# Kernel tuning notes

Measured on AMD Instinct MI355X. Metric: run time of the kernel, lower is better.

## Reference

```python
import jax
import jax.numpy as jnp
from jax import lax
import numpy as np

D_MODEL = 1024
BATCH = 32
SEQ = 256
DEPTH = 2
DEC_BATCH = 2
DEC_SEQ = 1024
PAST_LEN = 256

GRID_W = 64
EPS = 1e-6
N_MOD = 6
SSD_HEADDIM = 64
SSD_HEADS = D_MODEL // SSD_HEADDIM
SSD_INNER = SSD_HEADS * SSD_HEADDIM
SSD_GROUPS = 2
SSD_STATE = 128
SSD_CONV_W = 3
SSD_CHUNK = 128
SSD_XBC = SSD_INNER + 2 * SSD_GROUPS * SSD_STATE
SC_WIDTH = D_MODEL
SC_CONV_W = 3
MIX0_IN = SSD_INNER + SSD_XBC + 2 * SSD_HEADS + 3 * SC_WIDTH
MIX0_OUT = SSD_INNER + SC_WIDTH
NA_HEAD_DIM = 64
NA_HEADS = D_MODEL // NA_HEAD_DIM
NA_INNER = NA_HEADS * NA_HEAD_DIM
NA_KH = 8
NA_KW = 16
Q_BLOCK = 128
D_FF = ((8 * D_MODEL // 3 + 255) // 256) * 256
FFN_CONV_W = 3
N_SSD_LAYERS = (DEPTH + 1) // 2
N_NA_LAYERS = DEPTH // 2


def rmsnorm(x, g):
    xf = x.astype(jnp.float32)
    y = xf * lax.rsqrt(jnp.mean(xf * xf, axis=-1, keepdims=True) + EPS)
    return (y * g.astype(jnp.float32)).astype(x.dtype)


def dwconv(x, w):
    k, ch = w.shape
    pl = (k - 1) // 2
    return lax.conv_general_dilated(x, w[:, None, :].astype(x.dtype), window_strides=(1,),
                                    padding=[(pl, k - 1 - pl)], dimension_numbers=('NWC', 'WIO', 'NWC'),
                                    feature_group_count=ch)


def ssd_scan(x, dt, a, bm, cm, h0):
    b, l, h, p = x.shape
    nc = l // SSD_CHUNK

    def chunks(t):
        return t.reshape((b, nc, SSD_CHUNK) + t.shape[2:])

    xd = chunks(x * dt[..., None])
    bm, cm = chunks(bm), chunks(cm)
    a_cs = jnp.cumsum(jnp.moveaxis(chunks(dt * a), -1, 1), axis=-1)
    causal = jnp.tril(jnp.ones((SSD_CHUNK, SSD_CHUNK), dtype=bool))
    seg = a_cs[..., :, None] - a_cs[..., None, :]
    decay = jnp.where(causal, jnp.exp(jnp.where(causal, seg, 0.0)), 0.0)
    cb = jnp.einsum('bclhn,bcshn->bhcls', cm, bm) * decay
    y = jnp.einsum('bhcls,bcshp->bclhp', cb, xd)
    to_end = jnp.exp(a_cs[..., -1:] - a_cs)
    st = jnp.einsum('bclhn,bhcl,bclhp->bchpn', bm, to_end, xd)
    chunk_decay = jnp.exp(a_cs[..., -1])

    def step(hc, inp):
        s_c, d_c = inp
        return hc * d_c[..., None, None] + s_c, hc

    h_final, h_in = lax.scan(step, h0, (jnp.moveaxis(st, 1, 0), jnp.moveaxis(chunk_decay, -1, 0)))
    y = y + jnp.einsum('bclhn,cbhpn,bhcl->bclhp', cm, h_in, jnp.exp(a_cs))
    return y.reshape(b, l, h, p), h_final


def ssd_mixer(z, xbc, dt_raw, conv_w, conv_b, dt_bias, a_log, d_skip, norm_g, h0):
    b, l, _ = z.shape
    xbc = jax.nn.silu(dwconv(xbc, conv_w) + conv_b).astype(jnp.float32)
    xs, bm, cm = jnp.split(xbc, [SSD_INNER, SSD_INNER + SSD_GROUPS * SSD_STATE], axis=-1)
    xs = xs.reshape(b, l, SSD_HEADS, SSD_HEADDIM)
    rep = SSD_HEADS // SSD_GROUPS
    bm = jnp.repeat(bm.reshape(b, l, SSD_GROUPS, SSD_STATE), rep, axis=2)
    cm = jnp.repeat(cm.reshape(b, l, SSD_GROUPS, SSD_STATE), rep, axis=2)
    dt = jax.nn.softplus(dt_raw.astype(jnp.float32).reshape(b, l, 2, SSD_HEADS) + dt_bias.astype(jnp.float32))
    a = -jnp.exp(a_log.astype(jnp.float32))
    h0 = h0.astype(jnp.float32)
    y_f, s_f = ssd_scan(xs, dt[:, :, 0], a[0], bm, cm, h0[:, 0])

    def flip(t):
        return jnp.flip(t, axis=1)

    y_b, s_b = ssd_scan(flip(xs), flip(dt[:, :, 1]), a[1], flip(bm), flip(cm), h0[:, 1])
    y = y_f + flip(y_b) + xs * jnp.sum(d_skip.astype(jnp.float32), axis=0)[:, None]
    y = y.reshape(b, l, SSD_INNER) * jax.nn.silu(z.astype(jnp.float32))
    y = rmsnorm(y, norm_g).astype(z.dtype)
    return y, jnp.stack([s_f, s_b], axis=1)


def mixer_ssd_conv(h, P, e, h0):
    u = h @ P['ssd_w_in'][e]
    s1 = SSD_INNER
    s2 = s1 + SSD_XBC
    s3 = s2 + 2 * SSD_HEADS
    s4 = s3 + SC_WIDTH
    s5 = s4 + SC_WIDTH
    z, xbc, dt_raw, bg, cg, xin = jnp.split(u, [s1, s2, s3, s4, s5], axis=-1)
    y_a, states = ssd_mixer(z, xbc, dt_raw, P['ssd_conv_w'][e], P['ssd_conv_b'][e], P['ssd_dt_bias'][e],
                            P['ssd_a_log'][e], P['ssd_d'][e], P['ssd_norm_g'][e], h0)
    y_b = bg * dwconv(cg * xin, P['sc_conv_w'][e])
    return jnp.concatenate([y_a, y_b], axis=-1) @ P['mix0_w_out'][e], states


def split_heads(t, b, l):
    return t.reshape(b, l, NA_HEADS, NA_HEAD_DIM)


def dense_context_attention(q, k, v):
    b, s, h, d = q.shape
    qb = jnp.moveaxis(q.reshape(b, s // Q_BLOCK, Q_BLOCK, h, d), 1, 0)

    def one_block(qi):
        sc = jnp.einsum('bqhd,bkhd->bhqk', qi, k).astype(jnp.float32) * (d ** -0.5)
        p = jax.nn.softmax(sc, axis=-1).astype(v.dtype)
        return jnp.einsum('bhqk,bkhd->bqhd', p, v)

    o = lax.map(one_block, qb)
    return jnp.moveaxis(o, 0, 1).reshape(b, s, h * d)


def na_context(h, P, o):
    b, s, _ = h.shape
    q, k, v = [split_heads(t, b, s) for t in jnp.split(h @ P['na_w_qkv'][o], 3, axis=-1)]
    y = dense_context_attention(q, k, v)
    return y @ P['na_w_out'][o], k, v


def na_latent(h, P, o, k_ctx, v_ctx):
    b, l, _ = h.shape
    rows = l // GRID_W
    kh = min(NA_KH, rows)
    nb = GRID_W // NA_KW
    span = 2 * NA_KW
    q, k, v = [split_heads(t, b, l) for t in jnp.split(h @ P['na_w_qkv'][o], 3, axis=-1)]
    r = np.arange(rows)
    row_idx = np.clip(r - kh // 2, 0, rows - kh)[:, None] + np.arange(kh)
    qcol = np.arange(GRID_W).reshape(nb, NA_KW)
    col_idx = np.clip(np.arange(nb) * NA_KW - NA_KW // 2, 0, GRID_W - span)[:, None] + np.arange(span)
    col_start = np.clip(qcol - NA_KW // 2, 0, GRID_W - NA_KW)
    col_ok = (col_idx[:, None, :] >= col_start[:, :, None]) & (col_idx[:, None, :] < col_start[:, :, None] + NA_KW)
    dr = row_idx - r[:, None] + NA_KH - 1
    dc = np.clip(col_idx[:, None, :] - qcol[:, :, None] + NA_KW - 1, 0, 2 * NA_KW - 2)
    rpb = P['na_rpb'][o].astype(jnp.float32)
    bias = rpb[:, dr[:, None, None, :, None], dc[None, :, :, None, :]]
    bias = jnp.where(col_ok[None, None, :, :, None, :], bias, -jnp.inf)
    bias = jnp.moveaxis(bias, 0, 2).reshape(rows, nb, NA_HEADS, NA_KW, kh * span)
    kg = k.reshape(b, rows, GRID_W, NA_HEADS, NA_HEAD_DIM)
    vg = v.reshape(b, rows, GRID_W, NA_HEADS, NA_HEAD_DIM)
    ri = row_idx[:, None, :, None]
    ci = col_idx[None, :, None, :]
    n_loc = kh * span
    k_loc = kg[:, ri, ci].reshape(b, rows, nb, n_loc, NA_HEADS, NA_HEAD_DIM)
    v_loc = vg[:, ri, ci].reshape(b, rows, nb, n_loc, NA_HEADS, NA_HEAD_DIM)
    qb = q.reshape(b, rows, nb, NA_KW, NA_HEADS, NA_HEAD_DIM)
    scale = NA_HEAD_DIM ** -0.5
    s_loc = jnp.einsum('brjqhd,brjkhd->brjhqk', qb, k_loc).astype(jnp.float32) * scale + bias
    s_ctx = jnp.einsum('brjqhd,bshd->brjhqs', qb, k_ctx).astype(jnp.float32) * scale
    p = jax.nn.softmax(jnp.concatenate([s_loc, s_ctx], axis=-1), axis=-1).astype(v.dtype)
    out = (jnp.einsum('brjhqk,brjkhd->brjqhd', p[..., :n_loc], v_loc)
           + jnp.einsum('brjhqs,bshd->brjqhd', p[..., n_loc:], v_ctx))
    return out.reshape(b, l, NA_INNER) @ P['na_w_out'][o]


def conv_ffn(h, P, i):
    g = dwconv(h @ P['ffn_w_gate'][i], P['ffn_conv_w'][i])
    u = h @ P['ffn_w_up'][i]
    return (jax.nn.gelu(g) * u) @ P['ffn_w_down'][i]


def run_stream(x, cvec, P, is_ctx, state_ssd, cache_k, cache_v):
    new_ssd, new_k, new_v = [], [], []
    b = x.shape[0]
    for i in range(DEPTH):
        m = jax.nn.silu(cvec) @ P['ada_w'][i] + P['ada_b'][i]
        sh1, sc1, g1, sh2, sc2, g2 = jnp.split(m[:, None, :].astype(x.dtype), N_MOD, axis=-1)
        h = rmsnorm(x, P['norm_mix_g'][i]) * (1 + sc1) + sh1
        if i % 2 == 0:
            e = i // 2
            if is_ctx:
                h0 = jnp.zeros((b, 2, SSD_HEADS, SSD_HEADDIM, SSD_STATE), jnp.float32)
            else:
                h0 = state_ssd[:, e]
            y, st = mixer_ssd_conv(h, P, e, h0)
            new_ssd.append(st.astype(x.dtype))
        else:
            o = i // 2
            if is_ctx:
                y, k, v = na_context(h, P, o)
                new_k.append(k)
                new_v.append(v)
            else:
                y = na_latent(h, P, o, cache_k[:, o], cache_v[:, o])
        x = x + g1 * y
        h = rmsnorm(x, P['norm_ffn_g'][i]) * (1 + sc2) + sh2
        x = x + g2 * conv_ffn(h, P, i)
    return rmsnorm(x, P['final_norm_g']), new_ssd, new_k, new_v


def setup_inputs(seed: int = 0) -> dict:
    key = jax.random.key(seed)
    ks = iter(jax.random.split(key, 40))

    def nrm(shape, s):
        return jax.random.normal(next(ks), shape, jnp.float32) * s

    dt0 = jnp.exp(jax.random.uniform(next(ks), (N_SSD_LAYERS, 2, SSD_HEADS), jnp.float32,
                                     np.log(1e-3), np.log(1e-1)))
    return {
        'x_prompt': nrm((BATCH, SEQ, D_MODEL), 1.0),
        'x_sample': nrm((DEC_BATCH, DEC_SEQ, D_MODEL), 1.0),
        'state_ssd': nrm((DEC_BATCH, N_SSD_LAYERS, 2, SSD_HEADS, SSD_HEADDIM, SSD_STATE), 0.5),
        'cache_k': nrm((DEC_BATCH, N_NA_LAYERS, PAST_LEN, NA_HEADS, NA_HEAD_DIM), 1.0),
        'cache_v': nrm((DEC_BATCH, N_NA_LAYERS, PAST_LEN, NA_HEADS, NA_HEAD_DIM), 1.0),
        'c': nrm((DEC_BATCH, D_MODEL), 1.0),
        'c_ctx': nrm((D_MODEL,), 1.0),
        'ada_w': nrm((DEPTH, D_MODEL, N_MOD * D_MODEL), 0.5 * D_MODEL ** -0.5),
        'ada_b': nrm((DEPTH, N_MOD * D_MODEL), 0.01),
        'norm_mix_g': 1.0 + nrm((DEPTH, D_MODEL), 0.02),
        'norm_ffn_g': 1.0 + nrm((DEPTH, D_MODEL), 0.02),
        'ssd_w_in': nrm((N_SSD_LAYERS, D_MODEL, MIX0_IN), D_MODEL ** -0.5),
        'ssd_conv_w': nrm((N_SSD_LAYERS, SSD_CONV_W, SSD_XBC), SSD_CONV_W ** -0.5),
# ... rest of the reference not shown
```

## Files before the change

kernel.hip:

```cpp
#include <hip/hip_runtime.h>
#include <hip/hip_cooperative_groups.h>
#include <cstdio>
#include <cstdint>
namespace cg = cooperative_groups;

#define LAS __attribute__((address_space(3)))
typedef unsigned short bf16_t;
typedef short bf16x8 __attribute__((ext_vector_type(8)));
typedef float f32x4 __attribute__((ext_vector_type(4)));
typedef float f32x2 __attribute__((ext_vector_type(2)));
typedef unsigned u32x4 __attribute__((ext_vector_type(4)));
typedef unsigned u32x2 __attribute__((ext_vector_type(2)));

constexpr int D = 1024, T_CTX = 8192, T_LAT = 2048, T = 10240;
constexpr int NIN_SRC = 5664, NIN = 5888, NGU = 5632, DFF = 2816, NQKV = 3072;
constexpr int NTHREADS = 512, NWAVES = 8;
constexpr int LDS_BYTES = 147456;

constexpr size_t WS_BAR = 0;
constexpr size_t WS_MOD = 16384;
constexpr size_t WS_WIN = 262144;
constexpr size_t WS_WMO = WS_WIN + (size_t)NIN * 1024 * 2;
constexpr size_t WS_WGU0 = WS_WMO + (size_t)1024 * 2048 * 2;
constexpr size_t WS_WGU1 = WS_WGU0 + (size_t)NGU * 1024 * 2;
constexpr size_t WS_WDN0 = WS_WGU1 + (size_t)NGU * 1024 * 2;
constexpr size_t WS_WDN1 = WS_WDN0 + (size_t)1024 * DFF * 2;
constexpr size_t WS_WQKV = WS_WDN1 + (size_t)1024 * DFF * 2;
constexpr size_t WS_WNAO = WS_WQKV + (size_t)NQKV * 1024 * 2;
constexpr size_t WS_R1 = 62914560;
static_assert(WS_WNAO + (size_t)1024 * 1024 * 2 <= WS_R1, "weights overflow");
constexpr size_t WS_Z = WS_R1;
constexpr size_t WS_XR = WS_Z + (size_t)T * 1024 * 2;
constexpr size_t WS_BCX = WS_XR + (size_t)T * 1536 * 2;
constexpr size_t WS_GU = WS_R1;
constexpr size_t WS_QKV = WS_R1;
constexpr size_t WS_YB = WS_XR;
constexpr size_t WS_YPART = WS_XR + (size_t)T * 1024 * 4;
static_assert(WS_YPART + (size_t)T * 1024 * 4 <= WS_BCX + (size_t)T * 3072 * 2, "SSD partials overflow R1");
constexpr size_t WS_R2 = WS_R1 + (size_t)T * 5632 * 2;
constexpr size_t WS_XC = WS_R2;
constexpr size_t WS_YCAT = WS_XC + (size_t)T * 1536 * 2;
constexpr size_t WS_H = WS_R2;
constexpr size_t WS_ACT = WS_R1;
constexpr size_t WS_ATT = WS_R2;
constexpr size_t WS_DTRAW = WS_YCAT + (size_t)T * 2048 * 2;
constexpr size_t WS_DT = WS_DTRAW + (size_t)T * 32 * 4;
constexpr size_t WS_HALO = WS_DT + (size_t)T * 32 * 4;
constexpr size_t WS_END = WS_HALO + (size_t)12 * 2816 * 4;
static_assert(WS_END <= 268435456ull, "workspace over 256 MiB");

constexpr size_t OUT_Y = 0, OUT_STATE = 10485760, OUT_K = 18874368, OUT_V = 27262976;

__device__ __forceinline__ unsigned f2bf(float f) { unsigned u = __builtin_bit_cast(unsigned, f); return (u + 0x7fffu + ((u >> 16) & 1u)) >> 16; }
__device__ __forceinline__ unsigned pk2(float lo, float hi) { unsigned r; asm("v_cvt_pk_bf16_f32 %0, %1, %2" : "=v"(r) : "v"(lo), "v"(hi)); return r; }
__device__ __forceinline__ float bflo(unsigned w) { return __builtin_bit_cast(float, w << 16); }
__device__ __forceinline__ float bfhi(unsigned w) { return __builtin_bit_cast(float, w & 0xffff0000u); }
__device__ __forceinline__ float bf1(bf16_t h) { return __builtin_bit_cast(float, ((unsigned)h) << 16); }
__device__ __forceinline__ float wave_sum(float v) {
#pragma unroll
    for (int o = 1; o < 64; o <<= 1) v += __shfl_xor(v, o);
    return v;
}
__device__ __forceinline__ float silu_f(float x) { return x * __builtin_amdgcn_rcpf(1.f + __builtin_amdgcn_exp2f(-1.4426950409f * x)); }
__device__ __forceinline__ float gelu_fast(float x) { const float t = x * (1.5957691216f + 0.0713548163f * x * x); return x * __builtin_amdgcn_rcpf(1.f + __builtin_amdgcn_exp2f(-1.4426950409f * t)); }
__device__ __forceinline__ float gelu_tanh_f(float x) {
    const float u = 0.7978845608028654f * (x + 0.044715f * x * x * x);
    const float e = __expf(-2.f * fabsf(u)); float th = (1.f - e) / (1.f + e); th = u < 0.f ? -th : th;
    return 0.5f * x * (1.f + th);
}
#define LDS_BARRIER() do { asm volatile("s_waitcnt lgkmcnt(0)" ::: "memory"); __builtin_amdgcn_s_barrier(); asm volatile("" ::: "memory"); } while (0)
#define MFMA16(a, b, c) __builtin_amdgcn_mfma_f32_16x16x32_bf16((a), (b), (c), 0, 0, 0)

namespace pg8 {
constexpr int BM = 256, BK = 64, HALF = 128, HTB = HALF * BK * 2, STAGE_BYTES = 8 * HTB, NXCD = 8, WGM = 8;
__host__ __device__ __forceinline__ int lds_byte(int r, int c) { const int st = (r >> 4) * 2 + (c >> 5), rr = r & 15, cc = c & 31, ob = rr * 64 + cc * 2; return st * 1024 + (ob ^ (((ob >> 9) & 1) << 5)); }
__host__ __device__ __forceinline__ void stage_rc(int b, int& R, int& C) { const int st = b / 1024, sb = b % 1024, swz = sb ^ (((sb >> 9) & 1) << 5); R = (st >> 1) * 16 + swz / 64; C = (st & 1) * 32 + (swz % 64) / 2; }
__host__ __device__ __forceinline__ int perm32(int rho) { const int n = rho >> 4, i = rho & 15; return 8 * (i >> 2) + 4 * n + (i & 3); }
struct Unit { int pm, pn; };
struct Gemm { const bf16_t* A; const bf16_t* Bt; int M, N, K; };
struct StaticOrder {
    int nM, nN, nwg, G, c, wgm;
    __device__ void init(int M, int N, int G_, int c_) { nM = M / BM; nN = N / BM; nwg = nM * nN; G = G_; c = c_; wgm = (nN == 4) ? 5 : WGM; }
    __device__ bool next(int i, Unit& u) const {
        const long L = (long)i * G + c; if (L >= nwg) return false;
        int wgid = (int)L; { const int q = nwg / NXCD, r = nwg % NXCD, xcd = wgid % NXCD, off = wgid / NXCD; wgid = (xcd < r ? xcd * (q + 1) : r * (q + 1) + (xcd - r) * q) + off; }
        const int nig = wgm * nN, gid = wgid / nig, fm = gid * wgm, gsz = (nM - fm) < wgm ? (nM - fm) : wgm;
        u.pm = fm + ((wgid % nig) % gsz); u.pn = (wgid % nig) / gsz; return true;
    }
};
__device__ __forceinline__ unsigned cvt_pk_bf16(float lo, float hi) { unsigned r; asm volatile("v_cvt_pk_bf16_f32 %0, %1, %2" : "=v"(r) : "v"(lo), "v"(hi)); return r; }

__device__ __forceinline__ void store_bf16_tile(const f32x4 (&acc)[2][2][4][2], bf16_t* base, int ldc, int row0, int col0) {
#pragma unroll
    for (int ai = 0; ai < 2; ++ai)
#pragma unroll
        for (int m = 0; m < 4; ++m) { bf16_t* rowp = base + (size_t)(row0 + ai * HALF + m * 16) * ldc + col0;
#pragma unroll
            for (int bj = 0; bj < 2; ++bj) { const f32x4 v0 = acc[ai][bj][m][0], v1 = acc[ai][bj][m][1];
                u32x4 w; w.x = cvt_pk_bf16(v0[0], v0[1]); w.y = cvt_pk_bf16(v0[2], v0[3]); w.z = cvt_pk_bf16(v1[0], v1[1]); w.w = cvt_pk_bf16(v1[2], v1[3]);
                *(u32x4*)(rowp + bj * HALF) = w; } }
}
struct EpiIn {
    static constexpr bool PERM = true, ALIGN = false;
    bf16_t* Z; bf16_t* XR; bf16_t* BCX; float* DTRAW;
    __device__ __forceinline__ void operator()(const f32x4 (&acc)[2][2][4][2], const Unit& u, int wr, int wc, int fr, int fq) const {
        const int row0 = u.pm * BM + wr * 64 + fr;
        if (u.pn == 22) {
            if (wc == 0) {
#pragma unroll
// ... 105 lines not shown
#pragma unroll
            for (int n = 0; n < 2; ++n) {
                ux[n] = rb > 0 ? *(const LAS f32x4*)(X + ((rb - 1) * 2 + 1) * 128 + cl + 4 * n) : hu[n];
                dx[n] = rb < 3 ? *(const LAS f32x4*)(X + ((rb + 1) * 2 + 0) * 128 + cl + 4 * n) : hd[n]; }
#pragma unroll
            for (int m = 0; m < 4; ++m) {
                u32x4 o;
#pragma unroll
                for (int n = 0; n < 2; ++n) {
                    const f32x4 g = acc[ai][0][m][n];
                    const f32x4 tu = dpp_ror1(g), td = dpp_ror15(g);
                    f32x4 eu, ed;
                    if (m > 0) eu = dpp_ror1(acc[ai][0][m > 0 ? m - 1 : 0][n]); else eu = ux[n];
                    if (m < 3) ed = dpp_ror15(acc[ai][0][m < 3 ? m + 1 : 3][n]); else ed = dx[n];
                    f32x4 a;
#pragma unroll
                    for (int e = 0; e < 4; ++e) { const float up = fr > 0 ? tu[e] : eu[e], dn = fr < 15 ? td[e] : ed[e];
                        a[e] = gelu_fast(w0[n][e] * up + w1[n][e] * g[e] + w2[n][e] * dn) * acc[ai][1][m][n][e]; }
                    if (n == 0) { o.x = cvt_pk_bf16(a[0], a[1]); o.y = cvt_pk_bf16(a[2], a[3]); } else { o.z = cvt_pk_bf16(a[0], a[1]); o.w = cvt_pk_bf16(a[2], a[3]); }
                }
                *(u32x4*)(ACTp + (size_t)(u.pm * BM + ai * HALF + wr * 64 + m * 16 + fr) * DFF + gc0) = o;
            }
        }
    }
};

template <class Epi>
__device__ __forceinline__ void gemm_phase(LAS unsigned char* lds, const Gemm g, const StaticOrder& S, const Epi& E) {
    int tid_ = threadIdx.x; asm volatile("" : "+v"(tid_));
    const int tid = tid_, wid = __builtin_amdgcn_readfirstlane(tid >> 6), lane = tid & 63, wr = wid >> 2, wc = wid & 3, fr = lane & 15, fq = lane >> 4;
    const int K = g.K, nt = K / BK;
    unsigned voffA[2], voffB[2];
#pragma unroll
    for (int i = 0; i < 2; ++i) { int R, C; stage_rc(tid * 16 + i * 8192, R, C); const int Rb = Epi::PERM ? ((R & ~31) + perm32(R & 31)) : R;
        voffA[i] = (unsigned)(R * K + C) * 2u; voffB[i] = (unsigned)(Rb * K + C) * 2u; }
    const size_t kstep = (size_t)(BK * 2);
    const size_t hstep = (size_t)HALF * K * 2;
    const size_t tstep = 2 * hstep;
    const unsigned ldsw = (unsigned)wid * 1024u;
    const int aoff = lds_byte(wr * 64 + fr, fq * 8), boff = lds_byte(wc * 32 + fr, fq * 8);
#define PG8_SA(b, h) (((b) * 2 + (h)) * HTB)
#define PG8_SB(b, h) ((4 + (b) * 2 + (h)) * HTB)
#define PG8_STAGE(bufoff, gbase, voff) do { _Pragma("unroll") for (int _i = 0; _i < 2; ++_i) \
        __builtin_amdgcn_global_load_lds((const unsigned*)((const char*)(gbase) + (voff)[_i]), (LAS unsigned*)(lds + (bufoff) + ldsw + _i * 8192), 16, 0, 0); } while (0)
#define PG8_LDA(dst, b, h) do { _Pragma("unroll") for (int m = 0; m < 4; ++m) _Pragma("unroll") for (int k = 0; k < 2; ++k) dst[m][k] = *(const LAS bf16x8*)(lds + PG8_SA(b, h) + aoff + m * 2048 + k * 1024); } while (0)
#define PG8_LDB(dst, b, h) do { _Pragma("unroll") for (int n = 0; n < 2; ++n) _Pragma("unroll") for (int k = 0; k < 2; ++k) dst[n][k] = *(const LAS bf16x8*)(lds + PG8_SB(b, h) + boff + n * 2048 + k * 1024); } while (0)
// ... 60 lines not shown
#pragma unroll
                for (int m = 0; m < 4; ++m)
#pragma unroll
                    for (int n = 0; n < 2; ++n) acc[a][b][m][n] = (f32x4){0.f, 0.f, 0.f, 0.f};
        cur = nxt; cA = nA; cB = nB; ++ui;
        if constexpr (Epi::ALIGN) { if (wr == 1) PG8_BAR; }
    }
    PG8_WAIT_V(0);
    if constexpr (!Epi::ALIGN) { if (wr == 0) PG8_BAR; }
    PG8_BAR;
#undef PG8_SA
#undef PG8_SB
#undef PG8_STAGE
#undef PG8_LDA
#undef PG8_LDB
#undef PG8_MMA
#undef PG8_WAIT_V
#undef PG8_WAIT_L
#undef PG8_BAR
#undef PG8_SCHED
}
}

__device__ __forceinline__ void norm_rows(int r0, int r1, const float* x_lo_, const float* x_hi_, const float* g, const float* modv, int sh_off, bf16_t* O, float* Of, int lane) {
    int curv = -1; f32x4 gs[4], shv[4], nx[4];
#pragma unroll
    for (int j = 0; j < 4; ++j) nx[j] = (f32x4){0.f, 0.f, 0.f, 0.f};
    if (r0 < r1) { const f32x4* xn = (const f32x4*)((r0 < T_CTX ? x_lo_ : x_hi_) + (size_t)r0 * 1024) + lane;
#pragma unroll
        for (int j = 0; j < 4; ++j) nx[j] = xn[64 * j]; }
    for (int m = r0; m < r1; ++m) {
        const int v = m < T_CTX ? 0 : 1 + ((m - T_CTX) >> 10);
        if (v != curv) { curv = v;
#pragma unroll
            for (int j = 0; j < 4; ++j) { const f32x4 gg = ((const f32x4*)g)[lane + 64 * j];
                if (modv) { const f32x4 a = ((const f32x4*)(modv + v * 6144 + sh_off + 1024))[lane + 64 * j]; gs[j] = gg * (a + 1.f); shv[j] = ((const f32x4*)(modv + v * 6144 + sh_off))[lane + 64 * j]; }
                else { gs[j] = gg; shv[j] = (f32x4){0.f, 0.f, 0.f, 0.f}; } } }
        f32x4 vv[4]; float s = 0.f;
#pragma unroll
        for (int j = 0; j < 4; ++j) { vv[j] = nx[j]; s += (vv[j].x * vv[j].x + vv[j].y * vv[j].y) + (vv[j].z * vv[j].z + vv[j].w * vv[j].w); }
        if (m + 1 < r1) { const f32x4* xn = (const f32x4*)((m + 1 < T_CTX ? x_lo_ : x_hi_) + (size_t)(m + 1) * 1024) + lane;
#pragma unroll
            for (int j = 0; j < 4; ++j) nx[j] = xn[64 * j]; }
        const float rstd = 1.f / sqrtf(wave_sum(s) * (1.f / 1024.f) + 1e-6f);
#pragma unroll
        for (int j = 0; j < 4; ++j) { const f32x4 y = vv[j] * rstd * gs[j] + shv[j];
            if (modv) { u32x2 wv; wv.x = pk2(y.x, y.y); wv.y = pk2(y.z, y.w); ((u32x2*)(O + (size_t)m * 1024))[lane + 64 * j] = wv; }
            else ((f32x4*)(Of + (size_t)m * 1024))[lane + 64 * j] = y; }
    }
}

#define XB_TMO      128
#define XB_XCNT(j)  (256  + 64 * (j))
#define XB_XSUB(j)  (1280 + 64 * (j))
#define XB_XGEN(j)  (2304 + 64 * (j))
#define XB_TOP      3328
#define XB_TOPGEN   3392
#define XCD_BAR_WORDS 3456
#define XB_SPIN_CAP (1u << 18)
__device__ __forceinline__ unsigned xb_ld(unsigned* p)              { return __hip_atomic_load(p, __ATOMIC_RELAXED, __HIP_MEMORY_SCOPE_AGENT); }
__device__ __forceinline__ unsigned xb_add(unsigned* p, unsigned v) { return __hip_atomic_fetch_add(p, v, __ATOMIC_RELAXED, __HIP_MEMORY_SCOPE_AGENT); }
__device__ __forceinline__ unsigned xb_xcc_id() { return (unsigned)__builtin_amdgcn_s_getreg((3 << 11) | 20) & 0xFu; }
#define XB_SPIN(cond, bar) do { unsigned _sp = 0; while (cond) { __builtin_amdgcn_s_sleep(1); \
    if ((++_sp & 255u) == 0u) { if (xb_ld(&(bar)[XB_TMO])) break; if (_sp > XB_SPIN_CAP) { atomicAdd(&(bar)[XB_TMO], 1u); break; } } } } while (0)
__device__ __forceinline__ void xcd_barrier_complete(unsigned* bar, unsigned x, unsigned& nloc, unsigned& nx) {
    const unsigned G = gridDim.x * gridDim.y * gridDim.z;
// ... 95 lines not shown
#define PHASE_IDS() unsigned char* ws = args.ws; asm volatile("" : "+s"(ws)); int tid_ = threadIdx.x; asm volatile("" : "+v"(tid_)); const int tid = tid_, lane = tid & 63, wave = __builtin_amdgcn_readfirstlane(tid >> 6); \
    const int gw = bx * NWAVES + wave, NGW = G * NWAVES; const size_t gt = (size_t)bx * NTHREADS + tid, NGT = (size_t)G * NTHREADS; (void)lane; (void)gw; (void)NGW; (void)gt; (void)NGT;
#define PHASE_WS() unsigned char* ws = args.ws; asm volatile("" : "+s"(ws));
#define MOD ((float*)(ws + WS_MOD))
#define WIN ((bf16_t*)(ws + WS_WIN))
#define WMO ((bf16_t*)(ws + WS_WMO))
#define WQKV ((bf16_t*)(ws + WS_WQKV))
#define WNAO ((bf16_t*)(ws + WS_WNAO))
#define Zb ((bf16_t*)(ws + WS_Z))
#define XR ((bf16_t*)(ws + WS_XR))
#define BCX ((bf16_t*)(ws + WS_BCX))
#define GU ((bf16_t*)(ws + WS_GU))
#define QKV ((bf16_t*)(ws + WS_QKV))
#define YB ((bf16_t*)(ws + WS_YB))
#define YPART ((bf16_t*)(ws + WS_YPART))
#define XC ((bf16_t*)(ws + WS_XC))
#define YCAT ((bf16_t*)(ws + WS_YCAT))
#define Hb ((bf16_t*)(ws + WS_H))
#define ACT ((bf16_t*)(ws + WS_ACT))
#define ATT ((bf16_t*)(ws + WS_ATT))
#define DTRAW ((float*)(ws + WS_DTRAW))
#define DT ((float*)(ws + WS_DT))
#define OUTY (args.out + OUT_Y)
#define x_lo (args.in[I_XP])
#define x_hi (args.in[I_XS] - (size_t)T_CTX * 1024)
#define IN(k) (lo <= (k) && (k) < hi)
#define MISC_OFF (LDS_BYTES - 64)
#define SEAM(k) do { if (IN(k) && IN((k) + 1)) xcd_barrier((unsigned*)(args.ws + WS_BAR), (volatile LAS unsigned*)(lds + MISC_OFF)); } while (0)


__device__ __forceinline__ int mat_items(int id) { return id == 0 ? 16 * 177 : id == 1 ? 32 * 32 : id <= 5 ? 16 * 88 : id <= 7 ? 44 * 32 : id == 8 ? 16 * 96 : 16 * 32; }
__device__ __forceinline__ void mat_item(const Args& args, unsigned char* ws, int id, int r, LAS float* scr, int lane) {
    if (id == 0) transpose_item(args.in[I_WIN], 1024, NIN_SRC, (bf16_t*)(ws + WS_WIN), 1, scr, r, lane);
    else if (id == 1) transpose_item(args.in[I_WMO], 2048, 1024, (bf16_t*)(ws + WS_WMO), 0, scr, r, lane);
    else if (id <= 5) { const int q = id - 2, layer = q >> 1, up = q & 1;
        transpose_item(args.in[up ? I_WU : I_WG] + (size_t)layer * 1024 * DFF, 1024, DFF, (bf16_t*)(ws + (layer ? WS_WGU1 : WS_WGU0)), 2 + up, scr, r, lane); }
    else if (id <= 7) { const int layer = id - 6;
        transpose_item(args.in[I_WD] + (size_t)layer * DFF * 1024, DFF, 1024, (bf16_t*)(ws + (layer ? WS_WDN1 : WS_WDN0)), 0, scr, r, lane); }
    else if (id == 8) transpose_item(args.in[I_WQKV], 1024, NQKV, (bf16_t*)(ws + WS_WQKV), 0, scr, r, lane);
    else transpose_item(args.in[I_WNAO], 1024, 1024, (bf16_t*)(ws + WS_WNAO), 0, scr, r, lane);
}
template <int STAGE>
__device__ __forceinline__ void prep_stage(const Args& args, LAS unsigned char* lds, const int vb, const int nvb) {
    unsigned char* ws = args.ws; int tid_ = threadIdx.x; asm volatile("" : "+v"(tid_)); const int tid = tid_, lane = tid & 63, wave = __builtin_amdgcn_readfirstlane(tid >> 6);
    constexpr int ada_layer = STAGE == 0 ? 0 : (STAGE == 2 ? 1 : -1);
    if (ada_layer >= 0) {
// ... 25 lines not shown
    constexpr int IDS[3][5] = {{0, 1, 0, 0, 0}, {2, 3, 6, 0, 0}, {4, 5, 7, 8, 9}};
    int total = 0;
#pragma unroll
    for (int j = 0; j < NID; ++j) total += mat_items(IDS[STAGE][j]);
    for (int it = vb * NWAVES + wave; it < total; it += nvb * NWAVES) {
        int r = it;
#pragma unroll
        for (int j = 0; j < NID; ++j) { const int n = mat_items(IDS[STAGE][j]); if (r >= 0 && r < n) mat_item(args, ws, IDS[STAGE][j], r, scr, lane); r -= n; }
    }
    if (STAGE == 0) { u32x4* z = (u32x4*)((bf16_t*)(ws + WS_WIN) + (size_t)NIN_SRC * 1024); const size_t n16 = (size_t)(NIN - NIN_SRC) * 1024 * 2 / 16;
        for (size_t i = (size_t)vb * NTHREADS + tid; i < n16; i += (size_t)nvb * NTHREADS) z[i] = (u32x4){0u, 0u, 0u, 0u}; }
    __syncthreads();
}

template <int layer>
__device__ __forceinline__ void layer_body(const Args& args, LAS unsigned char* lds, cg::grid_group& grid, const int lo, const int hi) {
    const int G = gridDim.x, bx = blockIdx.x;
        const int pb = 1 + layer * 10;
#define modl (MOD + layer * 3 * 6144)
        REP(pb) if (IN(pb)) {
            PHASE_IDS();
            const float* g = args.in[I_NMG] + layer * 1024;
            { const int rpw = (T + NGW - 1) / NGW, r0 = gw * rpw, r1 = min(T, r0 + rpw);
              norm_rows(r0, r1, layer == 0 ? x_lo : OUTY, layer == 0 ? x_hi : OUTY, g, modl, 0, Hb, nullptr, lane); }
        }
        SEAM(pb);
        if constexpr (layer == 0) {
            if (IN(2)) { PHASE_WS(); pg8::Gemm g{Hb, WIN, T, NIN, 1024}; pg8::StaticOrder S; S.init(T, NIN, G, bx); pg8::EpiIn E{Zb, XR, BCX, DTRAW}; pg8::gemm_phase(lds, g, S, E); }
            if constexpr (false) {}
            if ((((unsigned)PROBE_MASK >> (2)) & 1u)) if (IN(2)) { PHASE_WS(); pg8::Gemm g{Hb, WIN, T, NIN, 1024}; pg8::StaticOrder S; S.init(T, NIN, G, bx); pg8::EpiIn E{Zb, XR, BCX, DTRAW}; pg8::gemm_phase(lds, g, S, E); }
            SEAM(2);
            REP(3) if (IN(3)) {
                PHASE_IDS();
                const float* cw = args.in[I_CONVW]; const float* cb = args.in[I_CONVB]; const float* scw = args.in[I_SCW]; const float* dtb = args.in[I_DTB];
                const int ntask = (T / 8) * 320;
                for (int idx = (int)gt; idx < ntask; idx += (int)NGT) {
                    const int rbk = idx / 320, j = idx % 320, t0 = rbk * 8;
                    const int pos0 = t0 < T_CTX ? (t0 & 255) : ((t0 - T_CTX) & 1023), len = t0 < T_CTX ? 256 : 1024;
                    const bool hp = pos0 > 0, hn = pos0 + 8 < len;
                    const u32x4 z4 = {0u, 0u, 0u, 0u};
                    if (j < 192) {
                        const int c0 = 8 * j; const bf16_t* p = XR + (size_t)t0 * 1536 + c0;
                        float wa[8], wb[8], wc_[8], bb[8];
#pragma unroll
                        for (int q = 0; q < 2; ++q) { const f32x4 t0_ = *(const f32x4*)(cw + c0 + 4 * q), t1_ = *(const f32x4*)(cw + 1536 + c0 + 4 * q), t2_ = *(const f32x4*)(cw + 3072 + c0 + 4 * q), t3_ = *(const f32x4*)(cb + c0 + 4 * q);
#pragma unroll
                            for (int e = 0; e < 4; ++e) { wa[4 * q + e] = t0_[e]; wb[4 * q + e] = t1_[e]; wc_[4 * q + e] = t2_[e]; bb[4 * q + e] = t3_[e]; } }
// ... 225 lines not shown
                const float Dsum = dsk[hh] + dsk[16 + hh];
                for (int m = gw; m < T; m += NGW) {
                    const int gc = m >> 7, l = m & 127, w = l >> 4, fr = l & 15;
                    const size_t base = ((((size_t)gc * 16 + hh) * 512) + w * 64 + fq * 16 + fr) * 16;
                    f32x4 y[4]; float ss = 0.f;
#pragma unroll
                    for (int pt = 0; pt < 4; ++pt) {
                        const int c0 = hh * 64 + 16 * pt + 4 * fq;
                        const u32x2 yfp = *(const u32x2*)(YPART + base + 4 * pt), ybp = *(const u32x2*)(YB + base + 4 * pt);
                        const float yf[4] = {bflo(yfp.x), bfhi(yfp.x), bflo(yfp.y), bfhi(yfp.y)}, yb[4] = {bflo(ybp.x), bfhi(ybp.x), bflo(ybp.y), bfhi(ybp.y)};
                        const u32x2 xv = *(const u32x2*)(XC + (size_t)m * 1536 + c0), zv = *(const u32x2*)(Zb + (size_t)m * 1024 + c0);
                        const float xs[4] = {bflo(xv.x), bfhi(xv.x), bflo(xv.y), bfhi(xv.y)}, zs[4] = {bflo(zv.x), bfhi(zv.x), bflo(zv.y), bfhi(zv.y)};
#pragma unroll
                        for (int e = 0; e < 4; ++e) { const float o = (yf[e] + yb[e] + xs[e] * Dsum) * silu_f(zs[e]); y[pt][e] = o; ss += o * o; }
                    }
                    const float rstd = 1.f / sqrtf(wave_sum(ss) * (1.f / 1024.f) + 1e-6f);
#pragma unroll
                    for (int pt = 0; pt < 4; ++pt) { const int c0 = hh * 64 + 16 * pt + 4 * fq; const f32x4 gg = *(const f32x4*)(g + c0);
                        u32x2 o; o.x = pk2(y[pt][0] * rstd * gg[0], y[pt][1] * rstd * gg[1]); o.y = pk2(y[pt][2] * rstd * gg[2], y[pt][3] * rstd * gg[3]);
                        *(u32x2*)(YCAT + (size_t)m * 2048 + c0) = o; }
                }
            }
            SEAM(5);
            if (IN(6)) { if (G > 160 && bx >= 160) prep_stage<1>(args, lds, bx - 160, G - 160); else { PHASE_WS(); pg8::Gemm g{YCAT, WMO, T, 1024, 2048}; pg8::StaticOrder S; S.init(T, 1024, G, bx); pg8::EpiRes E{x_lo, x_hi, OUTY, modl + 2048}; pg8::gemm_phase(lds, g, S, E); } if (G <= 160) prep_stage<1>(args, lds, bx, G); }
            if constexpr (false) {}
            if ((((unsigned)PROBE_MASK >> (6)) & 1u)) if (IN(6)) { PHASE_WS(); pg8::Gemm g{YCAT, WMO, T, 1024, 2048}; pg8::StaticOrder S; S.init(T, 1024, G, bx); pg8::EpiRes E{x_lo, x_hi, OUTY, modl + 2048}; pg8::gemm_phase(lds, g, S, E); }
            SEAM(6);
        } else {
            if (IN(12)) { PHASE_WS(); pg8::Gemm g{Hb, WQKV, T, NQKV, 1024}; pg8::StaticOrder S; S.init(T, NQKV, G, bx); pg8::EpiQKV E{QKV, args.out + OUT_K, args.out + OUT_V}; pg8::gemm_phase(lds, g, S, E); }
            if constexpr (false) {}
            if ((((unsigned)PROBE_MASK >> (12)) & 1u)) if (IN(12)) { PHASE_WS(); pg8::Gemm g{Hb, WQKV, T, NQKV, 1024}; pg8::StaticOrder S; S.init(T, NQKV, G, bx); pg8::EpiQKV E{QKV, args.out + OUT_K, args.out + OUT_V}; pg8::gemm_phase(lds, g, S, E); }
            SEAM(12);
            REP(13)
            if (IN(13) && !SKIP_ATT) {
                PHASE_IDS();
                const int fr = lane & 15, fq = lane >> 4, w = wave;
                const float SCL = 0.125f * 1.4426950408889634f;
                for (int unit = bx; unit < 256 && !SKIP_NA; unit += G) {
                    const int b = unit >> 7, h = (unit >> 3) & 15, rp = unit & 7;
                    const int r = 2 * rp + (w >> 2), j = w & 3;
                    const int rb = min(max(2 * rp - 4, 0), 8), rs = min(max(r - 4, 0), 8), ro = rs - rb;
                    const int cs = min(max(16 * j - 8, 0), 32);
                    constexpr int KS = 72;
                    LAS bf16_t* sKc = (LAS bf16_t*)lds;
                    LAS bf16_t* sKl = (LAS bf16_t*)(lds + 36864);
                    LAS float* sRpb = (LAS float*)(lds + 36864 + 82944);
                    const size_t tokb = (size_t)T_CTX + (size_t)b * 1024;
// ... 138 lines not shown
                        for (int t = 0; t < 16; ++t)
#pragma unroll
                            for (int e = 0; e < 4; ++e) { const float p = __builtin_amdgcn_exp2f(sc[t][e] - mx); sc[t][e] = p; sum += p; }
                        sum += __shfl_xor(sum, 16); sum += __shfl_xor(sum, 32);
                        const float inv = 1.f / sum;
                        f32x4 O[4];
#pragma unroll
                        for (int dt = 0; dt < 4; ++dt) O[dt] = (f32x4){0.f, 0.f, 0.f, 0.f};
#pragma unroll
                        for (int u = 0; u < 8; ++u) {
                            u32x4 pf; pf.x = pk2(sc[2 * u][0], sc[2 * u][1]); pf.y = pk2(sc[2 * u][2], sc[2 * u][3]); pf.z = pk2(sc[2 * u + 1][0], sc[2 * u + 1][1]); pf.w = pk2(sc[2 * u + 1][2], sc[2 * u + 1][3]);
#pragma unroll
                            for (int dt = 0; dt < 4; ++dt) { const u32x2 va = *(const LAS u32x2*)(sVt + (16 * dt + fr) * VS + 32 * u + 4 * fq), vb = *(const LAS u32x2*)(sVt + (16 * dt + fr) * VS + 32 * u + 16 + 4 * fq);
                                u32x4 vf = {va.x, va.y, vb.x, vb.y}; O[dt] = MFMA16(__builtin_bit_cast(bf16x8, vf), __builtin_bit_cast(bf16x8, pf), O[dt]); }
                        }
#pragma unroll
                        for (int dt = 0; dt < 4; ++dt) { u32x2 pk; pk.x = pk2(O[dt][0] * inv, O[dt][1] * inv); pk.y = pk2(O[dt][2] * inv, O[dt][3] * inv);
                            *(u32x2*)(ATT + qtok * 1024 + h * 64 + 16 * dt + 4 * fq) = pk; }
                    }
                    __syncthreads();
                }
            }
            SEAM(13);
            if (IN(14)) { PHASE_WS(); pg8::Gemm g{ATT, WNAO, T, 1024, 1024}; pg8::StaticOrder S; S.init(T, 1024, G, bx); pg8::EpiRes E{OUTY, OUTY, OUTY, modl + 2048}; pg8::gemm_phase(lds, g, S, E); }
            SEAM(14);
        }
        const int pf = layer == 0 ? 7 : 15;
        REP(pf) if (IN(pf)) {
            PHASE_IDS();
            const float* g = args.in[I_NFG] + layer * 1024;
            { const int rpw = (T + NGW - 1) / NGW, r0 = gw * rpw, r1 = min(T, r0 + rpw);
              norm_rows(r0, r1, OUTY, OUTY, g, modl, 3072, Hb, nullptr, lane); }
            const bf16_t* WG = (const bf16_t*)(ws + (layer ? WS_WGU1 : WS_WGU0));
            float* HALO = (float*)(ws + WS_HALO);
            for (int it = gw; it < 12 * 176; it += NGW) {
                const int hr = it / 176, cb = it % 176;
                const int sq = hr / 6, kk = (hr % 6) >> 1, side = hr & 1;
                const int m = T_CTX + sq * 1024 + 256 * (kk + 1) - 1 + side;
                const float* sh = modl + (1 + sq) * 6144 + 3072; const float* sc = modl + (1 + sq) * 6144 + 4096;
                const f32x4* xr = (const f32x4*)(OUTY + (size_t)m * 1024) + lane;
                f32x4 v[4]; float ss = 0.f;
#pragma unroll
                for (int j = 0; j < 4; ++j) { v[j] = xr[64 * j]; ss += (v[j].x * v[j].x + v[j].y * v[j].y) + (v[j].z * v[j].z + v[j].w * v[j].w); }
                const float rstd = 1.f / sqrtf(wave_sum(ss) * (1.f / 1024.f) + 1e-6f);
#pragma unroll
                for (int j = 0; j < 4; ++j) { const f32x4 gg = ((const f32x4*)g)[lane + 64 * j], a = ((const f32x4*)sc)[lane + 64 * j], b = ((const f32x4*)sh)[lane + 64 * j];
                    const f32x4 y = v[j] * rstd * gg * (a + 1.f) + b; const unsigned p0 = pk2(y.x, y.y), p1 = pk2(y.z, y.w);
                    v[j] = (f32x4){bflo(p0), bfhi(p0), bflo(p1), bfhi(p1)}; }
#pragma unroll
                for (int cbat = 0; cbat < 2; ++cbat) {
                    u32x2 wv[8][4];
#pragma unroll
                    for (int c = 0; c < 8; ++c) { const int gc = cb * 16 + cbat * 8 + c; const bf16_t* wrow = WG + (size_t)(256 * (gc >> 7) + (gc & 127)) * 1024;
#pragma unroll
                        for (int j = 0; j < 4; ++j) wv[c][j] = ((const u32x2*)wrow)[lane + 64 * j]; }
                    float dd[8];
#pragma unroll
                    for (int c = 0; c < 8; ++c) { float d = 0.f;
#pragma unroll
                        for (int j = 0; j < 4; ++j) d += v[j].x * bflo(wv[c][j].x) + v[j].y * bfhi(wv[c][j].x) + v[j].z * bflo(wv[c][j].y) + v[j].w * bfhi(wv[c][j].y);
                        dd[c] = wave_sum(d); }
                    if (lane == 0) { float* hp_ = HALO + (size_t)hr * DFF + cb * 16 + cbat * 8;
                        *(f32x4*)hp_ = (f32x4){dd[0], dd[1], dd[2], dd[3]}; *(f32x4*)(hp_ + 4) = (f32x4){dd[4], dd[5], dd[6], dd[7]}; }
                }
            }
        }
        SEAM(pf);
        if (IN(pf + 1)) { PHASE_WS(); pg8::Gemm g{Hb, (const bf16_t*)(ws + (layer ? WS_WGU1 : WS_WGU0)), T, NGU, 1024}; pg8::StaticOrder S; S.init(T, NGU, G, bx); pg8::EpiGUF E{ACT, args.in[I_FCW] + (size_t)layer * 3 * DFF, (const float*)(ws + WS_HALO), (LAS float*)(lds + 131072)}; pg8::gemm_phase(lds, g, S, E); }
        if constexpr (false) {}
        if ((((unsigned)PROBE_MASK >> ((pf + 1))) & 1u)) if (IN(pf + 1)) { PHASE_WS(); pg8::Gemm g{Hb, (const bf16_t*)(ws + (layer ? WS_WGU1 : WS_WGU0)), T, NGU, 1024}; pg8::StaticOrder S; S.init(T, NGU, G, bx); pg8::EpiGUF E{ACT, args.in[I_FCW] + (size_t)layer * 3 * DFF, (const float*)(ws + WS_HALO), (LAS float*)(lds + 131072)}; pg8::gemm_phase(lds, g, S, E); }
        SEAM(pf + 1);
        if (IN(pf + 3)) { if (layer == 0 && G > 160 && bx >= 160) prep_stage<2>(args, lds, bx - 160, G - 160); else { PHASE_WS(); pg8::Gemm g{ACT, (const bf16_t*)(ws + (layer ? WS_WDN1 : WS_WDN0)), T, 1024, DFF}; pg8::StaticOrder S; S.init(T, 1024, G, bx); pg8::EpiRes E{OUTY, OUTY, OUTY, modl + 5120}; pg8::gemm_phase(lds, g, S, E); } if (layer == 0 && G <= 160) prep_stage<2>(args, lds, bx, G); }
        SEAM(pf + 3);

}

__global__ void __launch_bounds__(NTHREADS, 2) fwd_mega(Args args) {
    extern __shared__ __attribute__((aligned(16))) unsigned char lds_raw[];
    LAS unsigned char* lds = (LAS unsigned char*)lds_raw;
    cg::grid_group grid = cg::this_grid();
    const int G = gridDim.x, bx = blockIdx.x;
    const int lo = args.ph_lo, hi = args.ph_hi;
    if (threadIdx.x < 16) ((volatile LAS unsigned*)(lds + MISC_OFF))[threadIdx.x] = 0u;
    __syncthreads();
    if (hi - lo > 1 && threadIdx.x == 0) (void)xb_add(&((unsigned*)(args.ws + WS_BAR))[XB_XCNT(xb_xcc_id())], 1u);
    if (hi > 1000) grid.sync();
    if (IN(0)) prep_stage<0>(args, lds, blockIdx.x, gridDim.x);
    SEAM(0);

    layer_body<0>(args, lds, grid, lo, hi);
    layer_body<1>(args, lds, grid, lo, hi);
    if (IN(19)) {
        PHASE_IDS();
        const float* g = args.in[I_FNG];
        { const int rpw = (T + NGW - 1) / NGW, r0 = gw * rpw, r1 = min(T, r0 + rpw); norm_rows(r0, r1, OUTY, OUTY, g, nullptr, 0, nullptr, OUTY, lane); }
    }
#undef IN
#undef SEAM
}

#ifndef N_LAUNCH_PER_PHASE
#define N_LAUNCH_PER_PHASE 0
#endif
extern "C" void kernel_launch(void* const* d_in, const int* in_sizes, int n_in, void* d_out, int out_size, void* d_ws, size_t ws_size, hipStream_t stream) {
    static int grid = 0;
    if (grid == 0) {
        if (n_in != 28 || ws_size < WS_END) { fprintf(stderr, "kernel_launch: unexpected n_in %d or ws %zu (< %zu)\n", n_in, ws_size, (size_t)WS_END); grid = -1; return; }
        int dev = 0, cus = 0, per_cu = 0;
        hipGetDevice(&dev); hipDeviceGetAttribute(&cus, hipDeviceAttributeMultiprocessorCount, dev);
        if (hipFuncSetAttribute((const void*)fwd_mega, hipFuncAttributeMaxDynamicSharedMemorySize, LDS_BYTES) != hipSuccess) { fprintf(stderr, "hipFuncSetAttribute failed\n"); grid = -1; return; }
        if (hipOccupancyMaxActiveBlocksPerMultiprocessor(&per_cu, (const void*)fwd_mega, NTHREADS, LDS_BYTES) != hipSuccess || per_cu < 1) { fprintf(stderr, "occupancy query: %d\n", per_cu); per_cu = 1; }
        (void)hipGetLastError();
        grid = cus;
    }
    if (grid < 0) return;
    if (hipMemsetAsync((char*)d_ws + WS_BAR, 0, 16384, stream) != hipSuccess) { fprintf(stderr, "memset failed\n"); return; }
    Args a{};
    for (int i = 0; i < 28; ++i) a.in[i] = (const float*)d_in[i];
// ... 11 lines not shown
```

Measured before the change: 1.070 ms.

## Keep residual stream in bf16 workspace buffer instead of fp32 output

The residual stream between layers moves from the fp32 output buffer to a new bf16 workspace buffer. Residual-add GEMM epilogues now read the base as fp32 or bf16, prefetch it with double buffering, and write bf16. The norm, halo and final-norm passes read bf16. This halves the residual read/write traffic across several phases, at the cost of bf16 rounding in the residual accumulation. The per-shape grouping override (wgm=5 when nN==4) is also removed, so all GEMMs use a group size of 8.

```diff
diff --git a/kernel.hip b/kernel.hip
--- a/kernel.hip
+++ b/kernel.hip
@@ -37,7 +37,9 @@
 constexpr size_t WS_YB = WS_XR;
 constexpr size_t WS_YPART = WS_XR + (size_t)T * 1024 * 4;
 static_assert(WS_YPART + (size_t)T * 1024 * 4 <= WS_BCX + (size_t)T * 3072 * 2, "SSD partials overflow R1");
+constexpr size_t WS_XB = WS_R1 + 67108864;
 constexpr size_t WS_R2 = WS_R1 + (size_t)T * 5632 * 2;
+static_assert(WS_XB + (size_t)T * 1024 * 2 <= WS_R2 && (size_t)T * 3072 * 2 <= 67108864, "residual stream placement");
 constexpr size_t WS_XC = WS_R2;
 constexpr size_t WS_YCAT = WS_XC + (size_t)T * 1536 * 2;
 constexpr size_t WS_H = WS_R2;
@@ -79,12 +81,12 @@
 struct Unit { int pm, pn; };
 struct Gemm { const bf16_t* A; const bf16_t* Bt; int M, N, K; };
 struct StaticOrder {
-    int nM, nN, nwg, G, c, wgm;
-    __device__ void init(int M, int N, int G_, int c_) { nM = M / BM; nN = N / BM; nwg = nM * nN; G = G_; c = c_; wgm = (nN == 4) ? 5 : WGM; }
+    int nM, nN, nwg, G, c;
+    __device__ void init(int M, int N, int G_, int c_) { nM = M / BM; nN = N / BM; nwg = nM * nN; G = G_; c = c_; }
     __device__ bool next(int i, Unit& u) const {
         const long L = (long)i * G + c; if (L >= nwg) return false;
         int wgid = (int)L; { const int q = nwg / NXCD, r = nwg % NXCD, xcd = wgid % NXCD, off = wgid / NXCD; wgid = (xcd < r ? xcd * (q + 1) : r * (q + 1) + (xcd - r) * q) + off; }
-        const int nig = wgm * nN, gid = wgid / nig, fm = gid * wgm, gsz = (nM - fm) < wgm ? (nM - fm) : wgm;
+        const int nig = WGM * nN, gid = wgid / nig, fm = gid * WGM, gsz = (nM - fm) < WGM ? (nM - fm) : WGM;
         u.pm = fm + ((wgid % nig) % gsz); u.pn = (wgid % nig) / gsz; return true;
     }
 };
@@ -236,6 +238,42 @@
                 *(u32x4*)(ACTp + (size_t)(u.pm * BM + ai * HALF + wr * 64 + m * 16 + fr) * DFF + gc0) = o;
             }
         }
+    }
+};
+
+template <bool SRCF32> struct EpiResB {
+    static constexpr bool PERM = true, ALIGN = false;
+    const float* base_lo; const float* base_hi; const bf16_t* baseb; bf16_t* outb; const float* gate;
+    __device__ __forceinline__ void operator()(const f32x4 (&acc)[2][2][4][2], const Unit& u, int wr, int wc, int fr, int fq) const {
+        const int row0 = u.pm * BM + wr * 64 + fr, col0 = u.pn * BM + wc * 32 + 8 * fq;
+        const int v = u.pm < 32 ? 0 : 1 + ((u.pm - 32) >> 2);
+        const float* gv = gate + v * 6144 + col0;
+        f32x4 g[2][2];
+#pragma unroll
+        for (int bj = 0; bj < 2; ++bj)
+#pragma unroll
+            for (int n = 0; n < 2; ++n) g[bj][n] = *(const f32x4*)(gv + bj * HALF + 4 * n);
+        const float* basef = u.pm < 32 ? base_lo : base_hi;
+        f32x4 bf_[2][2][2][2]; u32x4 bh_[2][2][2];
+#define EPIRB_LOAD(buf, gi) do { _Pragma("unroll") for (int mm = 0; mm < 2; ++mm) { const size_t off_ = (size_t)(row0 + ((gi) >> 1) * HALF + (2 * ((gi) & 1) + mm) * 16) * 1024 + col0; \
+            _Pragma("unroll") for (int bj = 0; bj < 2; ++bj) { if (SRCF32) { bf_[buf][mm][bj][0] = *(const f32x4*)(basef + off_ + bj * HALF); bf_[buf][mm][bj][1] = *(const f32x4*)(basef + off_ + bj * HALF + 4); } \
+                else bh_[buf][mm][bj] = *(const u32x4*)(baseb + off_ + bj * HALF); } } } while (0)
+        EPIRB_LOAD(0, 0);
+#pragma unroll
+        for (int gi = 0; gi < 4; ++gi) {
+            if (gi < 3) EPIRB_LOAD((gi + 1) & 1, gi + 1);
+#pragma unroll
+            for (int mm = 0; mm < 2; ++mm) { const int ai = gi >> 1, m = 2 * (gi & 1) + mm; const size_t off = (size_t)(row0 + ai * HALF + m * 16) * 1024 + col0;
+#pragma unroll
+                for (int bj = 0; bj < 2; ++bj) {
+                    f32x4 b0, b1;
+                    if (SRCF32) { b0 = bf_[gi & 1][mm][bj][0]; b1 = bf_[gi & 1][mm][bj][1]; }
+                    else { const u32x4 h = bh_[gi & 1][mm][bj]; b0 = (f32x4){bflo(h.x), bfhi(h.x), bflo(h.y), bfhi(h.y)}; b1 = (f32x4){bflo(h.z), bfhi(h.z), bflo(h.w), bfhi(h.w)}; }
+                    const f32x4 x0 = b0 + g[bj][0] * acc[ai][bj][m][0], x1 = b1 + g[bj][1] * acc[ai][bj][m][1];
+                    u32x4 w; w.x = cvt_pk_bf16(x0[0], x0[1]); w.y = cvt_pk_bf16(x0[2], x0[3]); w.z = cvt_pk_bf16(x1[0], x1[1]); w.w = cvt_pk_bf16(x1[2], x1[3]);
+                    *(u32x4*)(outb + off + bj * HALF) = w; } }
+        }
+#undef EPIRB_LOAD
     }
 };
 
@@ -342,13 +380,18 @@
 }
 }
 
-__device__ __forceinline__ void norm_rows(int r0, int r1, const float* x_lo_, const float* x_hi_, const float* g, const float* modv, int sh_off, bf16_t* O, float* Of, int lane) {
+__device__ __forceinline__ f32x4 bf4_to_f32(u32x2 h) { return (f32x4){bflo(h.x), bfhi(h.x), bflo(h.y), bfhi(h.y)}; }
+__device__ __forceinline__ void norm_rows(int r0, int r1, const float* x_lo_, const float* x_hi_, const bf16_t* xb, const float* g, const float* modv, int sh_off, bf16_t* O, float* Of, int lane) {
     int curv = -1; f32x4 gs[4], shv[4], nx[4];
 #pragma unroll
     for (int j = 0; j < 4; ++j) nx[j] = (f32x4){0.f, 0.f, 0.f, 0.f};
-    if (r0 < r1) { const f32x4* xn = (const f32x4*)((r0 < T_CTX ? x_lo_ : x_hi_) + (size_t)r0 * 1024) + lane;
-#pragma unroll
-        for (int j = 0; j < 4; ++j) nx[j] = xn[64 * j]; }
+    if (r0 < r1) {
+        if (xb) { const u32x2* xn = (const u32x2*)(xb + (size_t)r0 * 1024) + lane;
+#pragma unroll
+            for (int j = 0; j < 4; ++j) nx[j] = bf4_to_f32(xn[64 * j]); }
+        else { const f32x4* xn = (const f32x4*)((r0 < T_CTX ? x_lo_ : x_hi_) + (size_t)r0 * 1024) + lane;
+#pragma unroll
+            for (int j = 0; j < 4; ++j) nx[j] = xn[64 * j]; } }
     for (int m = r0; m < r1; ++m) {
         const int v = m < T_CTX ? 0 : 1 + ((m - T_CTX) >> 10);
         if (v != curv) { curv = v;
@@ -359,9 +402,13 @@
         f32x4 vv[4]; float s = 0.f;
 #pragma unroll
         for (int j = 0; j < 4; ++j) { vv[j] = nx[j]; s += (vv[j].x * vv[j].x + vv[j].y * vv[j].y) + (vv[j].z * vv[j].z + vv[j].w * vv[j].w); }
-        if (m + 1 < r1) { const f32x4* xn = (const f32x4*)((m + 1 < T_CTX ? x_lo_ : x_hi_) + (size_t)(m + 1) * 1024) + lane;
-#pragma unroll
-            for (int j = 0; j < 4; ++j) nx[j] = xn[64 * j]; }
+        if (m + 1 < r1) {
+            if (xb) { const u32x2* xn = (const u32x2*)(xb + (size_t)(m + 1) * 1024) + lane;
+#pragma unroll
+                for (int j = 0; j < 4; ++j) nx[j] = bf4_to_f32(xn[64 * j]); }
+            else { const f32x4* xn = (const f32x4*)((m + 1 < T_CTX ? x_lo_ : x_hi_) + (size_t)(m + 1) * 1024) + lane;
+#pragma unroll
+                for (int j = 0; j < 4; ++j) nx[j] = xn[64 * j]; } }
         const float rstd = 1.f / sqrtf(wave_sum(s) * (1.f / 1024.f) + 1e-6f);
 #pragma unroll
         for (int j = 0; j < 4; ++j) { const f32x4 y = vv[j] * rstd * gs[j] + shv[j];
@@ -503,6 +550,7 @@
 #define DTRAW ((float*)(ws + WS_DTRAW))
 #define DT ((float*)(ws + WS_DT))
 #define OUTY (args.out + OUT_Y)
+#define XB ((bf16_t*)(ws + WS_XB))
 #define x_lo (args.in[I_XP])
 #define x_hi (args.in[I_XS] - (size_t)T_CTX * 1024)
 #define IN(k) (lo <= (k) && (k) < hi)
@@ -574,7 +622,7 @@
             PHASE_IDS();
             const float* g = args.in[I_NMG] + layer * 1024;
             { const int rpw = (T + NGW - 1) / NGW, r0 = gw * rpw, r1 = min(T, r0 + rpw);
-              norm_rows(r0, r1, layer == 0 ? x_lo : OUTY, layer == 0 ? x_hi : OUTY, g, modl, 0, Hb, nullptr, lane); }
+              norm_rows(r0, r1, x_lo, x_hi, layer == 0 ? (const bf16_t*)nullptr : (const bf16_t*)XB, g, modl, 0, Hb, nullptr, lane); }
         }
         SEAM(pb);
         if constexpr (layer == 0) {
@@ -846,7 +894,7 @@
                 }
             }
             SEAM(5);
-            if (IN(6)) { if (G > 160 && bx >= 160) prep_stage<1>(args, lds, bx - 160, G - 160); else { PHASE_WS(); pg8::Gemm g{YCAT, WMO, T, 1024, 2048}; pg8::StaticOrder S; S.init(T, 1024, G, bx); pg8::EpiRes E{x_lo, x_hi, OUTY, modl + 2048}; pg8::gemm_phase(lds, g, S, E); } if (G <= 160) prep_stage<1>(args, lds, bx, G); }
+            if (IN(6)) { if (G > 160 && bx >= 160) prep_stage<1>(args, lds, bx - 160, G - 160); else { PHASE_WS(); pg8::Gemm g{YCAT, WMO, T, 1024, 2048}; pg8::StaticOrder S; S.init(T, 1024, G, bx); pg8::EpiResB<true> E{x_lo, x_hi, nullptr, XB, modl + 2048}; pg8::gemm_phase(lds, g, S, E); } if (G <= 160) prep_stage<1>(args, lds, bx, G); }
             if constexpr (false) {}
             if ((((unsigned)PROBE_MASK >> (6)) & 1u)) if (IN(6)) { PHASE_WS(); pg8::Gemm g{YCAT, WMO, T, 1024, 2048}; pg8::StaticOrder S; S.init(T, 1024, G, bx); pg8::EpiRes E{x_lo, x_hi, OUTY, modl + 2048}; pg8::gemm_phase(lds, g, S, E); }
             SEAM(6);
@@ -1031,7 +1079,7 @@
                 }
             }
             SEAM(13);
-            if (IN(14)) { PHASE_WS(); pg8::Gemm g{ATT, WNAO, T, 1024, 1024}; pg8::StaticOrder S; S.init(T, 1024, G, bx); pg8::EpiRes E{OUTY, OUTY, OUTY, modl + 2048}; pg8::gemm_phase(lds, g, S, E); }
+            if (IN(14)) { PHASE_WS(); pg8::Gemm g{ATT, WNAO, T, 1024, 1024}; pg8::StaticOrder S; S.init(T, 1024, G, bx); pg8::EpiResB<false> E{nullptr, nullptr, XB, XB, modl + 2048}; pg8::gemm_phase(lds, g, S, E); }
             SEAM(14);
         }
         const int pf = layer == 0 ? 7 : 15;
@@ -1039,7 +1087,7 @@
             PHASE_IDS();
             const float* g = args.in[I_NFG] + layer * 1024;
             { const int rpw = (T + NGW - 1) / NGW, r0 = gw * rpw, r1 = min(T, r0 + rpw);
-              norm_rows(r0, r1, OUTY, OUTY, g, modl, 3072, Hb, nullptr, lane); }
+              norm_rows(r0, r1, nullptr, nullptr, XB, g, modl, 3072, Hb, nullptr, lane); }
             const bf16_t* WG = (const bf16_t*)(ws + (layer ? WS_WGU1 : WS_WGU0));
             float* HALO = (float*)(ws + WS_HALO);
             for (int it = gw; it < 12 * 176; it += NGW) {
@@ -1047,10 +1095,10 @@
                 const int sq = hr / 6, kk = (hr % 6) >> 1, side = hr & 1;
                 const int m = T_CTX + sq * 1024 + 256 * (kk + 1) - 1 + side;
                 const float* sh = modl + (1 + sq) * 6144 + 3072; const float* sc = modl + (1 + sq) * 6144 + 4096;
-                const f32x4* xr = (const f32x4*)(OUTY + (size_t)m * 1024) + lane;
+                const u32x2* xr = (const u32x2*)(XB + (size_t)m * 1024) + lane;
                 f32x4 v[4]; float ss = 0.f;
 #pragma unroll
-                for (int j = 0; j < 4; ++j) { v[j] = xr[64 * j]; ss += (v[j].x * v[j].x + v[j].y * v[j].y) + (v[j].z * v[j].z + v[j].w * v[j].w); }
+                for (int j = 0; j < 4; ++j) { v[j] = bf4_to_f32(xr[64 * j]); ss += (v[j].x * v[j].x + v[j].y * v[j].y) + (v[j].z * v[j].z + v[j].w * v[j].w); }
                 const float rstd = 1.f / sqrtf(wave_sum(ss) * (1.f / 1024.f) + 1e-6f);
 #pragma unroll
                 for (int j = 0; j < 4; ++j) { const f32x4 gg = ((const f32x4*)g)[lane + 64 * j], a = ((const f32x4*)sc)[lane + 64 * j], b = ((const f32x4*)sh)[lane + 64 * j];
@@ -1079,7 +1127,7 @@
         if constexpr (false) {}
         if ((((unsigned)PROBE_MASK >> ((pf + 1))) & 1u)) if (IN(pf + 1)) { PHASE_WS(); pg8::Gemm g{Hb, (const bf16_t*)(ws + (layer ? WS_WGU1 : WS_WGU0)), T, NGU, 1024}; pg8::StaticOrder S; S.init(T, NGU, G, bx); pg8::EpiGUF E{ACT, args.in[I_FCW] + (size_t)layer * 3 * DFF, (const float*)(ws + WS_HALO), (LAS float*)(lds + 131072)}; pg8::gemm_phase(lds, g, S, E); }
         SEAM(pf + 1);
-        if (IN(pf + 3)) { if (layer == 0 && G > 160 && bx >= 160) prep_stage<2>(args, lds, bx - 160, G - 160); else { PHASE_WS(); pg8::Gemm g{ACT, (const bf16_t*)(ws + (layer ? WS_WDN1 : WS_WDN0)), T, 1024, DFF}; pg8::StaticOrder S; S.init(T, 1024, G, bx); pg8::EpiRes E{OUTY, OUTY, OUTY, modl + 5120}; pg8::gemm_phase(lds, g, S, E); } if (layer == 0 && G <= 160) prep_stage<2>(args, lds, bx, G); }
+        if (IN(pf + 3)) { if (layer == 0 && G > 160 && bx >= 160) prep_stage<2>(args, lds, bx - 160, G - 160); else { PHASE_WS(); pg8::Gemm g{ACT, (const bf16_t*)(ws + (layer ? WS_WDN1 : WS_WDN0)), T, 1024, DFF}; pg8::StaticOrder S; S.init(T, 1024, G, bx); pg8::EpiResB<false> E{nullptr, nullptr, XB, XB, modl + 5120}; pg8::gemm_phase(lds, g, S, E); } if (layer == 0 && G <= 160) prep_stage<2>(args, lds, bx, G); }
         SEAM(pf + 3);
 
 }
@@ -1102,7 +1150,7 @@
     if (IN(19)) {
         PHASE_IDS();
         const float* g = args.in[I_FNG];
-        { const int rpw = (T + NGW - 1) / NGW, r0 = gw * rpw, r1 = min(T, r0 + rpw); norm_rows(r0, r1, OUTY, OUTY, g, nullptr, 0, nullptr, OUTY, lane); }
+        { const int rpw = (T + NGW - 1) / NGW, r0 = gw * rpw, r1 = min(T, r0 + rpw); norm_rows(r0, r1, nullptr, nullptr, XB, g, nullptr, 0, nullptr, OUTY, lane); }
     }
 #undef IN
 #undef SEAM
```

New measurement: 1.032 ms. 3.6% less time.
